# Kernel tuning notes

Hardware: AMD Instinct MI355X
Metric: run time of the kernel (lower is better)

Reference implementation:

```python
"""Hybrid decoder trunk: 4 post-norm (DeepNorm) layers, each = half-step SwiGLU -> parallel-head-group token mixer (RG-LRU group + sliding-window GQA-with-sinks group) -> half-step SwiGLU.

Inputs: x (BATCH, SEQ, D_MODEL) float32 plus learned parameters (per-layer tensors stacked on a leading DEPTH axis).
Output: (BATCH, SEQ, D_MODEL); the 16 prepended meta tokens are dropped.
"""
import jax, jax.numpy as jnp
from jax import lax

D_MODEL = 1024
BATCH = 16
SEQ = 2048
DEPTH = 4

N_META = 16
D_FF = 2816
REC_WIDTH = 512
REC_BLOCKS = 8
REC_BLOCK_DIM = REC_WIDTH // REC_BLOCKS
CONV_WIDTH = 4
LRU_C = 8.0
N_Q_HEADS = 8
N_KV_HEADS = 2
Q_PER_KV = N_Q_HEADS // N_KV_HEADS
HEAD_DIM = 64
ATTN_WIDTH = N_Q_HEADS * HEAD_DIM
KV_WIDTH = N_KV_HEADS * HEAD_DIM
WINDOW = 128
BLOCK = 128
ROPE_DIM = HEAD_DIM // 4
ROPE_THETA = 500000.0
D_IN = 2 * REC_WIDTH + ATTN_WIDTH + 2 * KV_WIDTH
D_MIX = REC_WIDTH + ATTN_WIDTH
DEEPNORM_ALPHA = (2.0 * DEPTH) ** 0.25
DEEPNORM_BETA = (8.0 * DEPTH) ** -0.25
LN_EPS = 1e-5
RMS_EPS = 1e-6
NEG_INF = -1e30


def layer_norm(x, g, b):
    xf = x.astype(jnp.float32)
    mu = jnp.mean(xf, axis=-1, keepdims=True)
    var = jnp.mean(jnp.square(xf - mu), axis=-1, keepdims=True)
    return ((xf - mu) * lax.rsqrt(var + LN_EPS) * g.astype(jnp.float32) + b.astype(jnp.float32)).astype(x.dtype)


def rms_norm(x, g):
    xf = x.astype(jnp.float32)
    ms = jnp.mean(jnp.square(xf), axis=-1, keepdims=True)
    return (xf * lax.rsqrt(ms + RMS_EPS) * g.astype(jnp.float32)).astype(x.dtype)


def swiglu(x, w_gate, w_up, w_down):
    return (jax.nn.silu(x @ w_gate) * (x @ w_up)) @ w_down


def causal_depthwise_conv(x, w, b):
    L = x.shape[1]
    xp = jnp.pad(x, ((0, 0), (CONV_WIDTH - 1, 0), (0, 0)))
    y = b + xp[:, 0:L] * w[0]
    for k in range(1, CONV_WIDTH):
        y = y + xp[:, k:k + L] * w[k]
    return y


def rglru(x, wa, ba, wx, bx, lam):
    B, L, _ = x.shape
    xb = x.reshape(B, L, REC_BLOCKS, REC_BLOCK_DIM)
    r = jax.nn.sigmoid(jnp.einsum('blhi,hij->blhj', xb, wa).reshape(B, L, REC_WIDTH) + ba).astype(jnp.float32)
    i = jax.nn.sigmoid(jnp.einsum('blhi,hij->blhj', xb, wx).reshape(B, L, REC_WIDTH) + bx)
    log_a = -LRU_C * jax.nn.softplus(-lam.astype(jnp.float32)) * r
    a = jnp.exp(log_a)
    gated_x = jnp.sqrt(-jnp.expm1(2.0 * log_a)) * (i * x).astype(jnp.float32)

    def combine(c1, c2):
        a1, b1 = c1
        a2, b2 = c2
        return a1 * a2, a2 * b1 + b2

    _, h = lax.associative_scan(combine, (a, gated_x), axis=1)
    return h.astype(x.dtype)


def rope_tables(L):
    pos = jnp.arange(L, dtype=jnp.float32)
    inv_freq = ROPE_THETA ** (-jnp.arange(0, ROPE_DIM, 2, dtype=jnp.float32) / ROPE_DIM)
    ang = pos[:, None] * inv_freq[None, :]
    return jnp.cos(ang), jnp.sin(ang)


def apply_partial_rope(t, cos, sin):
    tf = t.astype(jnp.float32)
    x1 = tf[..., :ROPE_DIM // 2]
    x2 = tf[..., ROPE_DIM // 2:ROPE_DIM]
    c = cos[None, :, None, :]
    s = sin[None, :, None, :]
    out = jnp.concatenate([x1 * c - x2 * s, x2 * c + x1 * s, tf[..., ROPE_DIM:]], axis=-1)
    return out.astype(t.dtype)


def swa_sink_attention(q, k, v, sinks):
    """Causal sliding-window GQA with per-head sinks; meta tokens always visible.
    q (B, L, N_Q_HEADS, HEAD_DIM); k, v (B, L, N_KV_HEADS, HEAD_DIM); L = N_META + SEQ.
    The sequence is left-padded so the meta tokens form their own leading partial block."""
    B, L = q.shape[0], q.shape[1]
    pad = (-L) % BLOCK
    nb = (L + pad) // BLOCK
    padl = ((0, 0), (pad, 0), (0, 0), (0, 0))
    qb = jnp.pad(q, padl).reshape(B, nb, BLOCK, N_KV_HEADS, Q_PER_KV, HEAD_DIM)
    kb = jnp.pad(k, padl).reshape(B, nb, BLOCK, N_KV_HEADS, HEAD_DIM)
    vb = jnp.pad(v, padl).reshape(B, nb, BLOCK, N_KV_HEADS, HEAD_DIM)
    prev = ((0, 0), (1, 0), (0, 0), (0, 0), (0, 0))
    k_band = jnp.concatenate([jnp.pad(kb, prev)[:, :-1], kb], axis=2)
    v_band = jnp.concatenate([jnp.pad(vb, prev)[:, :-1], vb], axis=2)
    k_meta = k[:, :N_META]
    v_meta = v[:, :N_META]
    scale = HEAD_DIM ** -0.5
    s_band = jnp.einsum('bnqgrd,bnkgd->bngrqk', qb, k_band).astype(jnp.float32) * scale
    s_meta = jnp.einsum('bnqgrd,bmgd->bngrqm', qb, k_meta).astype(jnp.float32) * scale
    q_pos = jnp.arange(nb)[:, None] * BLOCK + jnp.arange(BLOCK)[None, :] - pad
    k_pos = (jnp.arange(nb)[:, None] - 1) * BLOCK + jnp.arange(2 * BLOCK)[None, :] - pad
    dist = q_pos[:, :, None] - k_pos[:, None, :]
    band_mask = (dist >= 0) & (dist < WINDOW) & (k_pos[:, None, :] >= N_META)
    meta_mask = jnp.arange(N_META)[None, None, :] <= q_pos[:, :, None]
    s_band = jnp.where(band_mask[None, :, None, None], s_band, NEG_INF)
    s_meta = jnp.where(meta_mask[None, :, None, None], s_meta, NEG_INF)
    sink = jnp.broadcast_to(sinks.astype(jnp.float32).reshape(1, 1, N_KV_HEADS, Q_PER_KV, 1, 1),
                            s_meta.shape[:-1] + (1,))
    probs = jax.nn.softmax(jnp.concatenate([sink, s_meta, s_band], axis=-1), axis=-1)
    p_meta = probs[..., 1:1 + N_META].astype(v.dtype)
    p_band = probs[..., 1 + N_META:].astype(v.dtype)
    o = (jnp.einsum('bngrqm,bmgd->bnqgrd', p_meta, v_meta)
         + jnp.einsum('bngrqk,bnkgd->bnqgrd', p_band, v_band))
    return o.reshape(B, nb * BLOCK, ATTN_WIDTH)[:, pad:]


def hybrid_mixer(h, w_in, conv_w, conv_b, ga_w, ga_b, gx_w, gx_b, lam, sinks, g_rec, g_attn, w_out, cos, sin):
    B, L, _ = h.shape
    proj = h @ w_in
    x_rec, gate, q, k, v = jnp.split(
        proj, [REC_WIDTH, 2 * REC_WIDTH, 2 * REC_WIDTH + ATTN_WIDTH, 2 * REC_WIDTH + ATTN_WIDTH + KV_WIDTH], axis=-1)
    x_rec = causal_depthwise_conv(x_rec, conv_w, conv_b)
    y_rec = rglru(x_rec, ga_w, ga_b, gx_w, gx_b, lam) * jax.nn.gelu(gate, approximate=True)
    q = apply_partial_rope(q.reshape(B, L, N_Q_HEADS, HEAD_DIM), cos, sin)
    k = apply_partial_rope(k.reshape(B, L, N_KV_HEADS, HEAD_DIM), cos, sin)
    v = v.reshape(B, L, N_KV_HEADS, HEAD_DIM)
    y_attn = swa_sink_attention(q, k, v, sinks)
    y = jnp.concatenate([rms_norm(y_rec, g_rec), rms_norm(y_attn, g_attn)], axis=-1)
    return y @ w_out


def setup_inputs(seed: int = 0) -> dict:
    key = jax.random.key(seed)
    ks = jax.random.split(key, 26)
    f32 = jnp.float32

    def nrm(k, shape, scale):
        return jax.random.normal(k, shape, f32) * scale

    u = jax.random.uniform(ks[12], (DEPTH, REC_WIDTH), f32, 0.9, 0.999)
    s = u ** (1.0 / LRU_C)
    lru_lambda = jnp.log(s) - jnp.log1p(-s)
    return {
        'x': nrm(ks[0], (BATCH, SEQ, D_MODEL), 1.0),
        'meta_tokens': nrm(ks[1], (N_META, D_MODEL), 1.0),
        'ffn1_w_gate': nrm(ks[2], (DEPTH, D_MODEL, D_FF), D_MODEL ** -0.5),
        'ffn1_w_up': nrm(ks[3], (DEPTH, D_MODEL, D_FF), D_MODEL ** -0.5),
        'ffn1_w_down': nrm(ks[4], (DEPTH, D_FF, D_MODEL), D_FF ** -0.5 * DEEPNORM_BETA),
        'ln1_g': 1.0 + nrm(ks[5], (DEPTH, D_MODEL), 0.02),
        'ln1_b': nrm(ks[6], (DEPTH, D_MODEL), 0.02),
        'w_in': nrm(ks[7], (DEPTH, D_MODEL, D_IN), D_MODEL ** -0.5),
        'conv_w': nrm(ks[8], (DEPTH, CONV_WIDTH, REC_WIDTH), CONV_WIDTH ** -0.5),
        'conv_b': nrm(ks[9], (DEPTH, REC_WIDTH), 0.02),
        'gate_a_w': nrm(ks[10], (DEPTH, REC_BLOCKS, REC_BLOCK_DIM, REC_BLOCK_DIM), REC_BLOCK_DIM ** -0.5),
        'gate_a_b': nrm(ks[11], (DEPTH, REC_WIDTH), 0.02),
        'gate_x_w': nrm(ks[13], (DEPTH, REC_BLOCKS, REC_BLOCK_DIM, REC_BLOCK_DIM), REC_BLOCK_DIM ** -0.5),
        'gate_x_b': nrm(ks[14], (DEPTH, REC_WIDTH), 0.02),
        'lru_lambda': lru_lambda,
        'attn_sinks': nrm(ks[15], (DEPTH, N_Q_HEADS), 0.5),
        'norm_rec_g': 1.0 + nrm(ks[16], (DEPTH, REC_WIDTH), 0.02),
        'norm_attn_g': 1.0 + nrm(ks[17], (DEPTH, ATTN_WIDTH), 0.02),
        'w_out': nrm(ks[18], (DEPTH, D_MIX, D_MODEL), D_MIX ** -0.5 * DEEPNORM_BETA),
        'ln2_g': 1.0 + nrm(ks[19], (DEPTH, D_MODEL), 0.02),
        'ln2_b': nrm(ks[20], (DEPTH, D_MODEL), 0.02),
        'ffn2_w_gate': nrm(ks[21], (DEPTH, D_MODEL, D_FF), D_MODEL ** -0.5),
        'ffn2_w_up': nrm(ks[22], (DEPTH, D_MODEL, D_FF), D_MODEL ** -0.5),
        'ffn2_w_down': nrm(ks[23], (DEPTH, D_FF, D_MODEL), D_FF ** -0.5 * DEEPNORM_BETA),
        'ln3_g': 1.0 + nrm(ks[24], (DEPTH, D_MODEL), 0.02),
        'ln3_b': nrm(ks[25], (DEPTH, D_MODEL), 0.02),
    }


def reference(x, meta_tokens, ffn1_w_gate, ffn1_w_up, ffn1_w_down, ln1_g, ln1_b, w_in, conv_w, conv_b,
              gate_a_w, gate_a_b, gate_x_w, gate_x_b, lru_lambda, attn_sinks, norm_rec_g, norm_attn_g,
              w_out, ln2_g, ln2_b, ffn2_w_gate, ffn2_w_up, ffn2_w_down, ln3_g, ln3_b):
    B = x.shape[0]
    meta = jnp.broadcast_to(meta_tokens[None].astype(x.dtype), (B, N_META, D_MODEL))
    h = jnp.concatenate([meta, x], axis=1)
    cos, sin = rope_tables(h.shape[1])
    for l in range(DEPTH):
        h = layer_norm(DEEPNORM_ALPHA * h + 0.5 * swiglu(h, ffn1_w_gate[l], ffn1_w_up[l], ffn1_w_down[l]),
                       ln1_g[l], ln1_b[l])
        m = hybrid_mixer(h, w_in[l], conv_w[l], conv_b[l], gate_a_w[l], gate_a_b[l], gate_x_w[l], gate_x_b[l],
                         lru_lambda[l], attn_sinks[l], norm_rec_g[l], norm_attn_g[l], w_out[l], cos, sin)
        h = layer_norm(DEEPNORM_ALPHA * h + m, ln2_g[l], ln2_b[l])
        h = layer_norm(DEEPNORM_ALPHA * h + 0.5 * swiglu(h, ffn2_w_gate[l], ffn2_w_up[l], ffn2_w_down[l]),
                       ln3_g[l], ln3_b[l])
    return h[:, N_META:]
```

## Files before the change

### kernel.hip

```cpp
#include <hip/hip_runtime.h>
#include <hip/hip_cooperative_groups.h>
#include <cstdio>
#include <cstdint>
namespace cg = cooperative_groups;
namespace pg8 {
#define PG8_LAS __attribute__((address_space(3)))
typedef unsigned short bf16_t;
typedef short bf16x8 __attribute__((ext_vector_type(8)));
typedef float f32x4 __attribute__((ext_vector_type(4)));
typedef unsigned u32x4 __attribute__((ext_vector_type(4)));
constexpr int BM = 256, BK = 64, HALF = 128, HTB = HALF * BK * 2  , STAGE_BYTES = 8 * HTB, NXCD = 8, WGM = 8;

__host__ __device__ __forceinline__ int lds_byte(int r, int c) { const int st = (r >> 4) * 2 + (c >> 5), rr = r & 15, cc = c & 31, ob = rr * 64 + cc * 2; return st * 1024 + (ob ^ (((ob >> 9) & 1) << 5)); }
__host__ __device__ __forceinline__ void stage_rc(int b, int& R, int& C) { const int st = b / 1024, sb = b % 1024, swz = sb ^ (((sb >> 9) & 1) << 5); R = (st >> 1) * 16 + swz / 64; C = (st & 1) * 32 + (swz % 64) / 2; }
__host__ __device__ __forceinline__ int perm32(int rho) { const int n = rho >> 4, i = rho & 15; return 8 * (i >> 2) + 4 * n + (i & 3); }

struct Unit { int pm, pn; };
struct Gemm { const bf16_t* A; const bf16_t* Bt; int M, N, K; };

struct StaticOrder {
    int nM, nN, nwg, G, c;
    __host__ __device__ void init(int M, int N, int G_, int c_) { nM = M / BM; nN = N / BM; nwg = nM * nN; G = G_; c = c_; }
    __host__ __device__ bool next(int i, Unit& u) const {
        const long L = (long)i * G + c; if (L >= nwg) return false;
// ... 279 lines not shown
        const int b = r / LTOK, t = r % LTOK;
        const float* src = t < NMETA ? a.in[1] + (size_t)t * DM : a.in[0] + ((size_t)b * SEQ + (t - NMETA)) * DM;
        const f32x4* s4 = (const f32x4*)src + lane; f32x4* d4 = (f32x4*)(HF + (size_t)r * DM) + lane; v2u* b2 = (v2u*)(HB + (size_t)r * DM) + lane;
#pragma unroll
        for (int j = 0; j < 4; ++j) { const f32x4 v = s4[64 * j]; d4[64 * j] = v; v2u o; o.x = pk2(v.x, v.y); o.y = pk2(v.z, v.w); b2[64 * j] = o; }
    }
    float* rope = (float*)(a.ws + WS_ROPE);
    for (int i = gw * 64 + lane; i < LTOK * 8; i += NGW * 64) {
        const int pos = i >> 3, f = i & 7;
        const float inv = __builtin_amdgcn_exp2f(-(float)f * (18.931568569324174f / 8.0f));
        const float ang = (float)pos * inv;
        const double rev = (double)ang * 0.15915494309189535; const float fr = (float)(rev - rint(rev));
        rope[pos * 16 + f] = __builtin_amdgcn_cosf(fr); rope[pos * 16 + 8 + f] = __builtin_amdgcn_sinf(fr);
    }
}

__device__ __forceinline__ void ln_rows(const float* gam, const float* bet, float* HF, bf16* HB, float* out, bool fin, int gw, int NGW, int lane) {
    f32x4 g4[4], b4[4];
#pragma unroll
    for (int j = 0; j < 4; ++j) { g4[j] = ((const f32x4*)gam)[lane + 64 * j]; b4[j] = ((const f32x4*)bet)[lane + 64 * j]; }
    for (int r = gw; r < MT; r += NGW) {
        f32x4* p = (f32x4*)(HF + (size_t)r * DM) + lane;
        f32x4 v[4]; float s = 0.f;
#pragma unroll
        for (int j = 0; j < 4; ++j) { v[j] = p[64 * j]; s += (v[j].x + v[j].y) + (v[j].z + v[j].w); }
        const float mean = wave_sum(s) * (1.f / DM); float s2 = 0.f;
#pragma unroll
        for (int j = 0; j < 4; ++j) { v[j] = v[j] - mean; s2 += (v[j].x * v[j].x + v[j].y * v[j].y) + (v[j].z * v[j].z + v[j].w * v[j].w); }
        const float rstd = 1.f / sqrtf(wave_sum(s2) * (1.f / DM) + LN_EPS);
        if (!fin) {
            v2u* b2 = (v2u*)(HB + (size_t)r * DM) + lane;
#pragma unroll
            for (int j = 0; j < 4; ++j) { const f32x4 o = v[j] * rstd * g4[j] + b4[j]; p[64 * j] = o; v2u w; w.x = pk2(o.x, o.y); w.y = pk2(o.z, o.w); b2[64 * j] = w; }
        } else {
            const int b = r / LTOK, t = r % LTOK;
            if (t >= NMETA) { f32x4* o4 = (f32x4*)(out + ((size_t)b * SEQ + (t - NMETA)) * DM) + lane;
#pragma unroll
                for (int j = 0; j < 4; ++j) o4[64 * j] = v[j] * rstd * g4[j] + b4[j]; }
        }
    }
}

__device__ __forceinline__ float gelu_tanh(float x) {
    const float u = 0.7978845608028654f * (x + 0.044715f * x * x * x);
    return x * __builtin_amdgcn_rcpf(1.0f + __builtin_amdgcn_exp2f(-2.0f * 1.4426950408889634f * u));
}
__device__ __forceinline__ float sigmoid_f(float x) { return __builtin_amdgcn_rcpf(1.0f + __builtin_amdgcn_exp2f(-1.4426950408889634f * x)); }
constexpr int REC_CH = 128, REC_NCH = (LTOK + REC_CH - 1) / REC_CH;
constexpr int SJ = 145;
__device__ __forceinline__ void rec_unit(LAS unsigned char* lds, const Args& a, int l, int b, int hb, int jh, const bf16* proj, bf16* ymix, float* stats, int tid, int wave, int lane) {
    LAS bf16* XC = (LAS bf16*)lds;
    LAS float* RA = (LAS float*)(lds + 18432);
    LAS float* IX = RA + 32 * SJ;
    LAS float* XF = IX + 32 * SJ;
    LAS float* HT = XF + 32 * SJ;
    const float* conv_w = a.in[8] + (size_t)l * 4 * 512; const float* conv_b = a.in[9] + (size_t)l * 512;
    const float* ga_w = a.in[10] + ((size_t)l * 8 + hb) * 4096; const float* ga_b = a.in[11] + (size_t)l * 512;
    const float* gx_w = a.in[12] + ((size_t)l * 8 + hb) * 4096; const float* gx_b = a.in[13] + (size_t)l * 512;
    const float* lam = a.in[14] + (size_t)l * 512; const float* g_rec = a.in[16] + (size_t)l * 512;
    const int hi = lane >> 5, l31 = lane & 31;
    const int seg = tid & 7, c0 = hb * 64 + seg * 8;
    float cw[4][8], cb[8];
#pragma unroll
    for (int e = 0; e < 8; ++e) { cb[e] = conv_b[c0 + e];
#pragma unroll
        for (int k = 0; k < 4; ++k) cw[k][e] = conv_w[k * 512 + c0 + e]; }
    const int rt = wave >> 1, gt = wave & 1;
    const float* gw_ = gt ? gx_w : ga_w;
    bf16x8 bfr[4];
#pragma unroll
    for (int ks = 0; ks < 4; ++ks) { unsigned w[4];
#pragma unroll
        for (int e = 0; e < 4; ++e) { const int k = 16 * ks + 8 * hi + 2 * e; w[e] = pk2(gw_[k * 64 + jh * 32 + l31], gw_[(k + 1) * 64 + jh * 32 + l31]); }
        v4u t; t.x = w[0]; t.y = w[1]; t.z = w[2]; t.w = w[3]; bfr[ks] = __builtin_bit_cast(bf16x8, t); }
    const float gbias = (gt ? gx_b : ga_b)[hb * 64 + jh * 32 + l31];
    const int sj = 4 * wave + (lane >> 4), ss_ = lane & 15, sc = hb * 64 + jh * 32 + sj;
    float cj;
    { const float x = __expf(-lam[sc]);
      const float sp = x < 0.05f ? x * (1.0f + x * (-0.5f + x * ((1.0f / 3.0f) + x * (-0.25f + x * 0.2f)))) : __logf(1.0f + x);
      cj = -8.0f * sp; }
    float hprev = 0.f;
    const int wt = tid >> 2, wq = tid & 3, wc0 = hb * 64 + jh * 32 + wq * 8;
    float gr[8];
#pragma unroll
    for (int e = 0; e < 8; ++e) gr[e] = g_rec[wc0 + e];

    for (int ch = 0; ch < REC_NCH; ++ch) {
        const int t0 = ch * REC_CH;
        v4u gatev = (v4u){0u, 0u, 0u, 0u};
        if (t0 + wt < LTOK) gatev = *(const v4u*)(proj + (size_t)row_of(b, t0 + wt) * DIN + 512 + wc0);
#pragma unroll
        for (int it = 0; it < 2; ++it) {
            const int tt = (tid >> 3) + 64 * it, t = t0 + tt;
            float o[8];
#pragma unroll
            for (int e = 0; e < 8; ++e) o[e] = cb[e];
            if (t < LTOK) {
#pragma unroll
                for (int k = 0; k < 4; ++k) { const int ts = t - 3 + k;
                    if (ts >= 0) { const v4u x = *(const v4u*)(proj + (size_t)row_of(b, ts) * DIN + c0);
                        o[0] += cw[k][0] * bflo(x.x); o[1] += cw[k][1] * bfhi(x.x); o[2] += cw[k][2] * bflo(x.y); o[3] += cw[k][3] * bfhi(x.y);
                        o[4] += cw[k][4] * bflo(x.z); o[5] += cw[k][5] * bfhi(x.z); o[6] += cw[k][6] * bflo(x.w); o[7] += cw[k][7] * bfhi(x.w); } }
            } else {
#pragma unroll
                for (int e = 0; e < 8; ++e) o[e] = 0.f;
            }
            v4u w; w.x = pk2(o[0], o[1]); w.y = pk2(o[2], o[3]); w.z = pk2(o[4], o[5]); w.w = pk2(o[6], o[7]);
            *(LAS v4u*)(XC + tt * 72 + seg * 8) = w;
            if ((seg >> 2) == jh) {
#pragma unroll
                for (int e = 0; e < 8; ++e) XF[((seg & 3) * 8 + e) * SJ + (tt >> 3) * 9 + (tt & 7)] = o[e];
            }
        }
        __syncthreads();
        {
            f32x16 acc;
#pragma unroll
            for (int i = 0; i < 16; ++i) acc[i] = 0.f;
#pragma unroll
            for (int ks = 0; ks < 4; ++ks) { const bf16x8 af = *(const LAS bf16x8*)(XC + (32 * rt + l31) * 72 + 16 * ks + 8 * hi);
                acc = __builtin_amdgcn_mfma_f32_32x32x16_bf16(af, bfr[ks], acc, 0, 0, 0); }
            LAS float* G = gt ? IX : RA;
#pragma unroll
            for (int i = 0; i < 16; ++i) { const int tt = 32 * rt + crow(i, hi); G[l31 * SJ + (tt >> 3) * 9 + (tt & 7)] = sigmoid_f(acc[i] + gbias); }
        }
        __syncthreads();
        {
            float av[8], gv[8]; float A = 1.f, H = 0.f;
            const int base = sj * SJ + ss_ * 9;
#pragma unroll
            for (int i = 0; i < 8; ++i) {
                const float ra = RA[base + i], ix = IX[base + i], xf = XF[base + i];
                const float la = cj * ra; const float ai = __expf(la);
                const float x2 = 2.0f * la;
                const float em = (x2 > -0.02f) ? -x2 * (1.0f + x2 * (0.5f + x2 * (1.0f / 6.0f))) : 1.0f - ai * ai;
                const float gi = sqrtf(em) * (ix * xf);
                av[i] = ai; gv[i] = gi; A *= ai; H = ai * H + gi;
            }
#pragma unroll
            for (int d = 1; d < 16; d <<= 1) { const float Ao = __shfl_up(A, d, 16), Ho = __shfl_up(H, d, 16); if (ss_ >= d) { H = A * Ho + H; A = A * Ao; } }
            float Ae = __shfl_up(A, 1, 16), He = __shfl_up(H, 1, 16); if (ss_ == 0) { Ae = 1.f; He = 0.f; }
            float h = Ae * hprev + He;
            const float Al = __shfl(A, 15, 16), Hl = __shfl(H, 15, 16);
            hprev = Al * hprev + Hl;
#pragma unroll
            for (int i = 0; i < 8; ++i) { h = av[i] * h + gv[i]; HT[(ss_ * 8 + i) * 33 + sj] = h; }
        }
        __syncthreads();
        {
            const int t = t0 + wt;
            float y[8]; float s2 = 0.f;
            const float gf[8] = {bflo(gatev.x), bfhi(gatev.x), bflo(gatev.y), bfhi(gatev.y), bflo(gatev.z), bfhi(gatev.z), bflo(gatev.w), bfhi(gatev.w)};
#pragma unroll
            for (int e = 0; e < 8; ++e) { y[e] = HT[wt * 33 + wq * 8 + e] * gelu_tanh(gf[e]); s2 += y[e] * y[e]; }
            s2 += __shfl_xor(s2, 1); s2 += __shfl_xor(s2, 2);
            if (t < LTOK) {
                const int r = row_of(b, t);
                v4u w; w.x = pk2(y[0] * gr[0], y[1] * gr[1]); w.y = pk2(y[2] * gr[2], y[3] * gr[3]); w.z = pk2(y[4] * gr[4], y[5] * gr[5]); w.w = pk2(y[6] * gr[6], y[7] * gr[7]);
                *(v4u*)(ymix + (size_t)r * DM + wc0) = w;
                if (wq == 0) __hip_atomic_fetch_add(stats + 2 * (size_t)r, s2, __ATOMIC_RELAXED, __HIP_MEMORY_SCOPE_AGENT);
            }
        }
    }
    __syncthreads();
}

constexpr int KS_STR = 72, VT_STR = 296, PS_STR = 40;
constexpr int ATT_KS = 0, ATT_VT = 288 * KS_STR * 2, ATT_PS = ATT_VT + 64 * VT_STR * 2;
__device__ __forceinline__ void attn_unit(LAS unsigned char* lds, const Args& a, int l, int b, int j, int g, const bf16* proj, bf16* ymix, float* stats, const float* rope, int tid, int wave, int lane) {
    LAS bf16* KS = (LAS bf16*)(lds + ATT_KS);
    LAS bf16* VT = (LAS bf16*)(lds + ATT_VT);
    LAS bf16* PS = (LAS bf16*)(lds + ATT_PS + wave * (32 * PS_STR * 2));
    const float* sinks = a.in[15] + l * 8; const float* g_attn = a.in[17] + (size_t)l * 512;
    const int hi = lane >> 5, l31 = lane & 31;
    const int kbase = NMETA + 128 * (j - 1);
    for (int it = tid; it < 288 * 4; it += NWAVES * 64) {
        const int kr = it >> 2, sg = it & 3;
        const int pos = kr < 32 ? kr : kbase + (kr - 32);
        const bool valid = (kr < NMETA) || (kr >= 32 && pos >= NMETA);
        v4u w0 = (v4u){0u, 0u, 0u, 0u}, w1 = w0;
        if (valid) {
            const bf16* src = proj + (size_t)row_of(b, pos) * DIN + 1536 + g * 64 + sg * 16;
            w0 = *(const v4u*)src; w1 = *(const v4u*)(src + 8);
            if (sg == 0) {
                const f32x4 c0 = *(const f32x4*)(rope + pos * 16), c1 = *(const f32x4*)(rope + pos * 16 + 4), s0 = *(const f32x4*)(rope + pos * 16 + 8), s1 = *(const f32x4*)(rope + pos * 16 + 12);
                const float x1[8] = {bflo(w0.x), bfhi(w0.x), bflo(w0.y), bfhi(w0.y), bflo(w0.z), bfhi(w0.z), bflo(w0.w), bfhi(w0.w)};
                const float x2[8] = {bflo(w1.x), bfhi(w1.x), bflo(w1.y), bfhi(w1.y), bflo(w1.z), bfhi(w1.z), bflo(w1.w), bfhi(w1.w)};
                const float cc[8] = {c0.x, c0.y, c0.z, c0.w, c1.x, c1.y, c1.z, c1.w}, sn[8] = {s0.x, s0.y, s0.z, s0.w, s1.x, s1.y, s1.z, s1.w};
                float o1[8], o2[8];
#pragma unroll
                for (int e = 0; e < 8; ++e) { o1[e] = x1[e] * cc[e] - x2[e] * sn[e]; o2[e] = x2[e] * cc[e] + x1[e] * sn[e]; }
                w0.x = pk2(o1[0], o1[1]); w0.y = pk2(o1[2], o1[3]); w0.z = pk2(o1[4], o1[5]); w0.w = pk2(o1[6], o1[7]);
                w1.x = pk2(o2[0], o2[1]); w1.y = pk2(o2[2], o2[3]); w1.z = pk2(o2[4], o2[5]); w1.w = pk2(o2[6], o2[7]);
            }
        }
        *(LAS v4u*)(KS + kr * KS_STR + sg * 16) = w0; *(LAS v4u*)(KS + kr * KS_STR + sg * 16 + 8) = w1;
    }
    for (int it = tid; it < 288 * 8; it += NWAVES * 64) {
        const int kr = it % 288, sg = it / 288;
        const int pos = kr < 32 ? kr : kbase + (kr - 32);
        const bool valid = (kr < NMETA) || (kr >= 32 && pos >= NMETA);
        v4u w = (v4u){0u, 0u, 0u, 0u};
        if (valid) w = *(const v4u*)(proj + (size_t)row_of(b, pos) * DIN + 1664 + g * 64 + sg * 8);
        LAS bf16* d = VT + (sg * 8) * VT_STR + kr;
        d[0 * VT_STR] = (bf16)(w.x & 0xffff); d[1 * VT_STR] = (bf16)(w.x >> 16); d[2 * VT_STR] = (bf16)(w.y & 0xffff); d[3 * VT_STR] = (bf16)(w.y >> 16);
        d[4 * VT_STR] = (bf16)(w.z & 0xffff); d[5 * VT_STR] = (bf16)(w.z >> 16); d[6 * VT_STR] = (bf16)(w.w & 0xffff); d[7 * VT_STR] = (bf16)(w.w >> 16);
    }
    __syncthreads();
    const int NT = 4 * (j == 0 ? 5 : 4);
    for (int wtile = wave; wtile < NT; wtile += NWAVES) {
        const int hq = wtile & 3, qt = wtile >> 2, h = 4 * g + hq;
        const int tq0 = qt < 4 ? NMETA + 128 * j + 32 * qt : 0;
        const int btb = qt < 4 ? qt : 0;
        const float sink = sinks[h];
        bf16x8 qf[4];
        {
            const int tq = tq0 + l31;
            const bf16* src = proj + (size_t)row_of(b, tq) * DIN + 1024 + h * 64;
            const v4u wa = *(const v4u*)src, wb = *(const v4u*)(src + 8);
            const f32x4 c0 = *(const f32x4*)(rope + tq * 16), c1 = *(const f32x4*)(rope + tq * 16 + 4), s0 = *(const f32x4*)(rope + tq * 16 + 8), s1 = *(const f32x4*)(rope + tq * 16 + 12);
            const float x1[8] = {bflo(wa.x), bfhi(wa.x), bflo(wa.y), bfhi(wa.y), bflo(wa.z), bfhi(wa.z), bflo(wa.w), bfhi(wa.w)};
            const float x2[8] = {bflo(wb.x), bfhi(wb.x), bflo(wb.y), bfhi(wb.y), bflo(wb.z), bfhi(wb.z), bflo(wb.w), bfhi(wb.w)};
            const float cc[8] = {c0.x, c0.y, c0.z, c0.w, c1.x, c1.y, c1.z, c1.w}, sn[8] = {s0.x, s0.y, s0.z, s0.w, s1.x, s1.y, s1.z, s1.w};
            float o[8];
#pragma unroll
            for (int e = 0; e < 8; ++e) o[e] = 0.125f * (hi == 0 ? x1[e] * cc[e] - x2[e] * sn[e] : x2[e] * cc[e] + x1[e] * sn[e]);
            v4u t; t.x = pk2(o[0], o[1]); t.y = pk2(o[2], o[3]); t.z = pk2(o[4], o[5]); t.w = pk2(o[6], o[7]); qf[0] = __builtin_bit_cast(bf16x8, t);
#pragma unroll
            for (int ks = 1; ks < 4; ++ks) { const v4u w = *(const v4u*)(src + 16 * ks + 8 * hi);
                v4u u; u.x = pk2(0.125f * bflo(w.x), 0.125f * bfhi(w.x)); u.y = pk2(0.125f * bflo(w.y), 0.125f * bfhi(w.y)); u.z = pk2(0.125f * bflo(w.z), 0.125f * bfhi(w.z)); u.w = pk2(0.125f * bflo(w.w), 0.125f * bfhi(w.w));
                qf[ks] = __builtin_bit_cast(bf16x8, u); }
        }
        f32x16 S[6];
#pragma unroll
        for (int kt = 0; kt < 6; ++kt) {
            const int kr0 = kt == 0 ? 0 : 32 + 32 * (btb + kt - 1);
            f32x16 acc;
#pragma unroll
            for (int i = 0; i < 16; ++i) acc[i] = 0.f;
#pragma unroll
            for (int ks = 0; ks < 4; ++ks) { const bf16x8 kf = *(const LAS bf16x8*)(KS + (kr0 + l31) * KS_STR + 16 * ks + 8 * hi);
                acc = __builtin_amdgcn_mfma_f32_32x32x16_bf16(qf[ks], kf, acc, 0, 0, 0); }
            const int tk = kt == 0 ? l31 : kbase + 32 * (btb + kt - 1) + l31;
#pragma unroll
            for (int i = 0; i < 16; ++i) { const int tq = tq0 + crow(i, hi);
                const bool ok = kt == 0 ? (l31 < NMETA && tk <= tq) : (tk >= NMETA && tk <= tq && tq - tk < 128);
                acc[i] = ok ? acc[i] : -1e30f; }
            S[kt] = acc;
        }
        float inv[16];
#pragma unroll
        for (int i = 0; i < 16; ++i) {
            float m = S[0][i];
#pragma unroll
            for (int kt = 1; kt < 6; ++kt) m = fmaxf(m, S[kt][i]);
#pragma unroll
            for (int o = 1; o < 32; o <<= 1) m = fmaxf(m, __shfl_xor(m, o));
            m = fmaxf(m, sink);
            float s = 0.f;
#pragma unroll
            for (int kt = 0; kt < 6; ++kt) { const float p = __expf(S[kt][i] - m); S[kt][i] = p; s += p; }
#pragma unroll
            for (int o = 1; o < 32; o <<= 1) s += __shfl_xor(s, o);
            inv[i] = 1.0f / (s + __expf(sink - m));
        }
        f32x16 O0, O1;
#pragma unroll
        for (int i = 0; i < 16; ++i) { O0[i] = 0.f; O1[i] = 0.f; }
#pragma unroll
        for (int kt = 0; kt < 6; ++kt) {
            const int kr0 = kt == 0 ? 0 : 32 + 32 * (btb + kt - 1);
#pragma unroll
            for (int i = 0; i < 16; ++i) PS[crow(i, hi) * PS_STR + l31] = (bf16)(pk2(S[kt][i] * inv[i], 0.f) & 0xffff);
            LDS_WAIT();
#pragma unroll
            for (int k2 = 0; k2 < 2; ++k2) {
                const bf16x8 pf = *(const LAS bf16x8*)(PS + l31 * PS_STR + 16 * k2 + 8 * hi);
                const bf16x8 v0 = *(const LAS bf16x8*)(VT + l31 * VT_STR + kr0 + 16 * k2 + 8 * hi);
                const bf16x8 v1 = *(const LAS bf16x8*)(VT + (32 + l31) * VT_STR + kr0 + 16 * k2 + 8 * hi);
                O0 = __builtin_amdgcn_mfma_f32_32x32x16_bf16(pf, v0, O0, 0, 0, 0);
                O1 = __builtin_amdgcn_mfma_f32_32x32x16_bf16(pf, v1, O1, 0, 0, 0);
            }
            LDS_WAIT();
        }
        const float ga0 = g_attn[h * 64 + l31], ga1 = g_attn[h * 64 + 32 + l31];
#pragma unroll
        for (int i = 0; i < 16; ++i) {
            const int tq = tq0 + crow(i, hi);
            float s2 = O0[i] * O0[i] + O1[i] * O1[i];
#pragma unroll
            for (int o = 1; o < 32; o <<= 1) s2 += __shfl_xor(s2, o);
            const bool ok = qt < 4 || tq < NMETA;
            if (ok) {
                const int r = row_of(b, tq);
                bf16* dst = ymix + (size_t)r * DM + 512 + h * 64;
                dst[l31] = (bf16)(pk2(O0[i] * ga0, 0.f) & 0xffff); dst[32 + l31] = (bf16)(pk2(O1[i] * ga1, 0.f) & 0xffff);
                if (l31 == 0) __hip_atomic_fetch_add(stats + 2 * (size_t)r + 1, s2, __ATOMIC_RELAXED, __HIP_MEMORY_SCOPE_AGENT);
            }
        }
    }
    __syncthreads();
}

constexpr int N_PHASES = 1 + 10 * DEPTH;
__global__ void __launch_bounds__(NWAVES * 64, 2) fwd_kernel(Args args) {
    extern __shared__ __attribute__((aligned(16))) unsigned char lds_raw[];
    LAS unsigned char* lds = (LAS unsigned char*)lds_raw;
    cg::grid_group grid = cg::this_grid();
    const int G = gridDim.x, bx = blockIdx.x;
    const int vcu = (G % 8 == 0) ? (bx % 8) * (G / 8) + bx / 8 : bx;
    const int NGW = G * NWAVES;
    unsigned char* ws = args.ws;
    float* HF = (float*)(ws + WS_HF);
    bf16* HB = (bf16*)args.out;
    bf16* ACT = (bf16*)(ws + WS_ACT); bf16* PROJ = (bf16*)(ws + WS_PROJ); bf16* YMIX = (bf16*)(ws + WS_YMIX);
    const float* rope = (const float*)(ws + WS_ROPE);

    for (int p = args.ph_lo; p < args.ph_hi; ++p) {
        int tid_ = threadIdx.x; asm volatile("" : "+v"(tid_));
        const int tid = tid_, lane = tid & 63, wave = __builtin_amdgcn_readfirstlane(tid >> 6), gw = vcu * NWAVES + wave;
        if (p == 0) {
            prologue(args, lds, HB, gw, NGW, wave, lane);
        } else {
            const int l = (p - 1) / 10, s = (p - 1) % 10;
            const bf16* Wl = (const bf16*)(ws + WS_W) + (size_t)l * W_LAYER;
            float* stats = (float*)(ws + WS_STATS) + (size_t)l * MT * 2;
            if (s == 0 || s == 7) {
                pg8::Gemm g{HB, Wl + (s == 0 ? OFF_GU1 : OFF_GU2), MT, 2 * DFF, DM}; pg8::StaticOrder S; S.init(MT, 2 * DFF, G, bx);
                pg8::EpiSwiGLU E{ACT, DFF};
                pg8::gemm_phase<pg8::EpiSwiGLU, pg8::StaticOrder, true, true>(lds, g, S, E);
            } else if (s == 1 || s == 8) {
                pg8::Gemm g{ACT, Wl + (s == 1 ? OFF_D1 : OFF_D2), MT, DM, DFF}; pg8::StaticOrder S; S.init(MT, DM, G, bx);
                pg8::EpiRes<false> E{HF, DM, DN_ALPHA, 0.5f, nullptr};
                pg8::gemm_phase<pg8::EpiRes<false>, pg8::StaticOrder, true, true>(lds, g, S, E);
            } else if (s == 2 || s == 6 || s == 9) {
                const int gi = s == 2 ? 5 : (s == 6 ? 19 : 24);
                ln_rows(args.in[gi] + (size_t)l * DM, args.in[gi + 1] + (size_t)l * DM, HF, HB, args.out, (l == DEPTH - 1 && s == 9), gw, NGW, lane);
            } else if (s == 3) {
                pg8::Gemm g{HB, Wl + OFF_IN, MT, DIN, DM}; pg8::StaticOrder S; S.init(MT, DIN, G, bx);
                pg8::EpiStore E{PROJ, DIN};
                pg8::gemm_phase<pg8::EpiStore, pg8::StaticOrder, true, true>(lds, g, S, E);
            } else if (s == 4) {
                for (int u = bx; u < 256 + 512; u += G) {
                    if (u < 256) rec_unit(lds, args, l, u >> 4, (u >> 1) & 7, u & 1, PROJ, YMIX, stats, tid, wave, lane);
                    else { const int v = u - 256; attn_unit(lds, args, l, v >> 5, (v >> 1) & 15, v & 1, PROJ, YMIX, stats, rope, tid, wave, lane); }
                }
            } else {
                pg8::Gemm g{YMIX, Wl + OFF_OUT, MT, DM, DM}; pg8::StaticOrder S; S.init(MT, DM, G, bx);
                pg8::EpiRes<true> E{HF, DM, DN_ALPHA, 1.0f, stats};
                pg8::gemm_phase<pg8::EpiRes<true>, pg8::StaticOrder, true, true>(lds, g, S, E);
            }
        }
        if (p + 1 < args.ph_hi) grid.sync();
    }
}

extern "C" void kernel_launch(void* const* d_in, const int* in_sizes, int n_in, void* d_out, int out_size, void* d_ws, size_t ws_size, hipStream_t stream) {
    static int grid = 0;
    if (grid == 0) {
        if (n_in != 26 || ws_size < WS_END || (size_t)out_size * 4 < (size_t)MT * DM * 2) { fprintf(stderr, "kernel_launch: unexpected sizes n_in %d ws %zu out %d\n", n_in, ws_size, out_size); grid = -1; return; }
        int dev = 0, cus = 0, per_cu = 0;
        hipGetDevice(&dev); hipDeviceGetAttribute(&cus, hipDeviceAttributeMultiprocessorCount, dev);
        if (hipFuncSetAttribute((const void*)fwd_kernel, hipFuncAttributeMaxDynamicSharedMemorySize, LDS_BYTES) != hipSuccess) { fprintf(stderr, "kernel_launch: hipFuncSetAttribute failed\n"); grid = -1; return; }
        if (hipOccupancyMaxActiveBlocksPerMultiprocessor(&per_cu, (const void*)fwd_kernel, NWAVES * 64, LDS_BYTES) != hipSuccess || per_cu < 1) { fprintf(stderr, "kernel_launch: occupancy query says %d\n", per_cu); per_cu = 1; }
        (void)hipGetLastError();
        grid = cus * 1;
    }
    if (grid < 0) return;
    hipMemsetAsync((char*)d_ws + WS_CTL, 0, CTL_BYTES, stream);
    Args a{};
    for (int i = 0; i < 26; ++i) a.in[i] = (const float*)d_in[i];
    a.out = (float*)d_out; a.ws = (unsigned char*)d_ws;
#if MK_LAUNCH_PER_PHASE
    for (int p = 0; p < N_PHASES; ++p) {
        a.ph_lo = p; a.ph_hi = p + 1; void* kargs[] = {&a};
        hipError_t e = hipLaunchCooperativeKernel((const void*)fwd_kernel, dim3(grid), dim3(NWAVES * 64), kargs, LDS_BYTES, stream);
        if (e != hipSuccess) { fprintf(stderr, "launch %d failed: %s\n", p, hipGetErrorString(e)); break; }
    }
#else
    a.ph_lo = 0; a.ph_hi = N_PHASES; void* kargs[] = {&a};
    hipError_t e = hipLaunchCooperativeKernel((const void*)fwd_kernel, dim3(grid), dim3(NWAVES * 64), kargs, LDS_BYTES, stream);
    if (e != hipSuccess) fprintf(stderr, "cooperative launch failed: %s (grid %d)\n", hipGetErrorString(e), grid);
#endif
}
```

Baseline: 8.243 ms.

## Replace cooperative grid.sync with hierarchical per-XCD atomic barrier

Every phase boundary after the prologue now uses a custom two-level barrier instead of cg grid.sync. Blocks first count arrivals on a per-XCD counter, and only the last arriver on each XCD touches a global top-level counter, then releases its XCD through a per-XCD generation word. The goal is to cut contention and latency across the roughly 40 grid-wide syncs per forward pass. The trade-off is reliance on HW_ID XCC readout, spin-waits with a timeout fallback, and workspace counters at WS_BAR that must be zeroed each launch, plus an LDS slot at MISC_OFF that must fit inside the allocated LDS.

```diff
diff --git a/kernel.hip b/kernel.hip
--- a/kernel.hip
+++ b/kernel.hip
@@ -605,11 +605,86 @@
     __syncthreads();
 }
 
+#define RLX_AGENT __ATOMIC_RELAXED, __HIP_MEMORY_SCOPE_AGENT
+#define XB_TMO      128
+#define XB_XCNT(j)  (256  + 64 * (j))
+#define XB_XSUB(j)  (1280 + 64 * (j))
+#define XB_XGEN(j)  (2304 + 64 * (j))
+#define XB_TOP      3328
+#define XB_TOPGEN   3392
+#define XCD_BAR_WORDS 3456
+#define XB_SPIN_CAP (1u << 18)
+
+__device__ __forceinline__ unsigned xb_ld(unsigned* p)              { return __hip_atomic_load(p, __ATOMIC_RELAXED, __HIP_MEMORY_SCOPE_AGENT); }
+__device__ __forceinline__ unsigned xb_add(unsigned* p, unsigned v) { return __hip_atomic_fetch_add(p, v, __ATOMIC_RELAXED, __HIP_MEMORY_SCOPE_AGENT); }
+__device__ __forceinline__ unsigned xb_xcc_id() { return (unsigned)__builtin_amdgcn_s_getreg((3 << 11) | 20) & 0xFu; }
+#define XB_SPIN(cond, bar) do { unsigned _sp = 0; while (cond) { __builtin_amdgcn_s_sleep(1); \
+    if ((++_sp & 255u) == 0u) { if (xb_ld(&(bar)[XB_TMO])) break; if (_sp > XB_SPIN_CAP) { atomicAdd(&(bar)[XB_TMO], 1u); break; } } } } while (0)
+
+struct XcdBarrier {
+    unsigned* bar; unsigned x;
+    volatile LAS unsigned* st;
+};
+
+__device__ __forceinline__ XcdBarrier xcd_barrier_post(unsigned* bar, volatile LAS unsigned* st) {
+    XcdBarrier b; b.bar = bar; b.x = xb_xcc_id(); b.st = st;
+    if (threadIdx.x == 0) (void)xb_add(&bar[XB_XCNT(b.x)], 1u);
+    return b;
+}
+__device__ __forceinline__ void xcd_barrier_complete(unsigned* bar, unsigned x, unsigned& nloc, unsigned& nx) {
+    const unsigned G = gridDim.x * gridDim.y * gridDim.z;
+    unsigned sum, cnt, mine, sp = 0u;
+    for (;;) {
+        sum = 0u; cnt = 0u; mine = 0u;
+#pragma unroll
+        for (unsigned j = 0; j < 16; ++j) { const unsigned c = xb_ld(&bar[XB_XCNT(j)]); sum += c; cnt += (c > 0u) ? 1u : 0u; mine = (j == x) ? c : mine; }
+        if (sum == G) break;
+        __builtin_amdgcn_s_sleep(1);
+        if ((++sp & 255u) == 0u) { if (xb_ld(&bar[XB_TMO])) break; if (sp > XB_SPIN_CAP) { atomicAdd(&bar[XB_TMO], 1u); break; } }
+    }
+    nloc = mine > 0u ? mine : 1u; nx = cnt > 0u ? cnt : 1u;
+}
+
+__device__ __forceinline__ void xcd_barrier(const XcdBarrier& b) {
+    asm volatile("s_waitcnt vmcnt(0)" ::: "memory");
+    __syncthreads();
+    if (threadIdx.x == 0) {
+        unsigned* bar = b.bar;
+        __builtin_amdgcn_s_waitcnt(0);
+        unsigned nloc = b.st[0], nx = b.st[1];
+        if (nloc == 0u) { xcd_barrier_complete(bar, b.x, nloc, nx); b.st[0] = nloc; b.st[1] = nx; }
+        const unsigned old = xb_add(&bar[XB_XSUB(b.x)], 1u);
+        const unsigned gen = old / nloc;
+        if (old + 1u == (gen + 1u) * nloc) {
+            __builtin_amdgcn_fence(__ATOMIC_RELEASE, "agent");
+            asm volatile("s_waitcnt vmcnt(0)" ::: "memory");
+            const unsigned og = xb_add(&bar[XB_TOP], 1u);
+            const unsigned tg = og / nx;
+            if (og + 1u == (tg + 1u) * nx) xb_add(&bar[XB_TOPGEN], 1u);
+            else XB_SPIN(xb_ld(&bar[XB_TOPGEN]) == tg, bar);
+            __builtin_amdgcn_fence(__ATOMIC_ACQUIRE, "agent");
+            xb_add(&bar[XB_XGEN(b.x)], 1u);
+            asm volatile("s_waitcnt vmcnt(0)" ::: "memory");
+        } else {
+            XB_SPIN(xb_ld(&bar[XB_XGEN(b.x)]) == gen, bar);
+            __builtin_amdgcn_fence(__ATOMIC_ACQUIRE, "agent");
+            asm volatile("s_waitcnt vmcnt(0)" ::: "memory");
+        }
+    }
+    __syncthreads();
+}
+
+constexpr size_t WS_BAR = 16384;
+constexpr int MISC_OFF = 131072 + 320;
 constexpr int N_PHASES = 1 + 10 * DEPTH;
 __global__ void __launch_bounds__(NWAVES * 64, 2) fwd_kernel(Args args) {
     extern __shared__ __attribute__((aligned(16))) unsigned char lds_raw[];
     LAS unsigned char* lds = (LAS unsigned char*)lds_raw;
     cg::grid_group grid = cg::this_grid();
+    volatile LAS unsigned* MISC = (volatile LAS unsigned*)(lds + MISC_OFF);
+    if (threadIdx.x < 32) MISC[threadIdx.x] = 0u;
+    __syncthreads();
+    XcdBarrier bar = xcd_barrier_post((unsigned*)(args.ws + WS_BAR), MISC + 8);
     const int G = gridDim.x, bx = blockIdx.x;
     const int vcu = (G % 8 == 0) ? (bx % 8) * (G / 8) + bx / 8 : bx;
     const int NGW = G * NWAVES;
@@ -654,7 +729,7 @@
                 pg8::gemm_phase<pg8::EpiRes<true>, pg8::StaticOrder, true, true>(lds, g, S, E);
             }
         }
-        if (p + 1 < args.ph_hi) grid.sync();
+        if (p + 1 < args.ph_hi) { if (p == 0) grid.sync(); else xcd_barrier(bar); }
     }
 }
 
```

Result: faster. 7.526 ms (-8.7%).
